# Kernel tuning notes

Measured on AMD Instinct MI355X. Metric: run time of the kernel, lower is better.

The kernel has to match this reference:

```python
"""One inference step of a hybrid diffusion / flow-matching backbone (DEPTH = 2 trunk layers).

Layer 0 (even): one combined input projection feeds two parallel head groups:
  A = differential softmax attention (4 heads, q/k halves of 64 dims, values of 128 dims,
      2-D axial rotary on latent tokens, per-head RMSNorm, (1 - lambda_init) scaling), and
  B = chunked spatial-gating MLP (4 groups x 128 channels, u * (W_s LN(v) + b) within 128-token chunks);
  their outputs are concatenated into one output projection.
Layer 1 (odd): C = short gated convolution y = W_out(B * conv3(C * W_in x)), centred depthwise width 3.
Every layer: adaLN shift/scale/gate from SiLU(c) (latent) or SiLU(c_ctx) (context), DeepNorm post-LN
  x <- LN(alpha * x + gate * f(x * (1 + scale) + shift)), followed by a squared-ReLU MLP (hidden 4*D_MODEL)
  with the same update rule.
Context tokens read only context tokens; latent queries of A attend in one softmax to all context keys
(cached, no position) plus all latent keys (with 2-D rotary). B and C treat context and latent as separate sequences.

Inputs:  x_prompt (BATCH, SEQ, D_MODEL), x_sample (DEC_BATCH, DEC_SEQ, D_MODEL),
         cache_k0 (DEC_BATCH, PAST_LEN, N_HEADS_A, 2, HEAD_DIM_A), cache_v0 (DEC_BATCH, PAST_LEN, N_HEADS_A, V_DIM_A),
         c (DEC_BATCH, D_MODEL), c_ctx (D_MODEL,), then the layer weights.
Outputs: (y_prompt (BATCH, SEQ, D_MODEL), y_sample (DEC_BATCH, DEC_SEQ, D_MODEL),
          new_k0 (BATCH, SEQ, N_HEADS_A, 2, HEAD_DIM_A), new_v0 (BATCH, SEQ, N_HEADS_A, V_DIM_A))
"""
import math
import jax, jax.numpy as jnp
from jax import lax

D_MODEL = 1024
BATCH = 32
SEQ = 256
DEPTH = 2
DEC_BATCH = 4
DEC_SEQ = 4096
PAST_LEN = 256

GRID_W = 64
N_HEADS_A = 4
HEAD_DIM_A = 64
V_DIM_A = 2 * HEAD_DIM_A
QK_WIDTH = N_HEADS_A * 2 * HEAD_DIM_A
WIDTH_A = N_HEADS_A * V_DIM_A
N_GROUPS_B = 4
CHUNK = 128
GROUP_DIM_B = 128
WIDTH_B = N_GROUPS_B * GROUP_DIM_B
IN_WIDTH_0 = 2 * QK_WIDTH + WIDTH_A + 2 * WIDTH_B
MIX_WIDTH_0 = WIDTH_A + WIDTH_B
WIDTH_C = D_MODEL
CONV_W = 3
D_FF = 4 * D_MODEL
ROPE_BASE = 10000.0
ROPE_PAIRS = HEAD_DIM_A // 4
LN_EPS = 1e-5
Q_BLOCK = 128
ALPHA = (2 * DEPTH) ** 0.25
BETA = (8 * DEPTH) ** -0.25
LAMBDA_INIT_0 = 0.8 - 0.6 * math.exp(-0.3 * 0)


def layer_norm(x, g, b):
    xf = x.astype(jnp.float32)
    mu = jnp.mean(xf, -1, keepdims=True)
    var = jnp.mean(jnp.square(xf - mu), -1, keepdims=True)
    return ((xf - mu) * lax.rsqrt(var + LN_EPS)).astype(x.dtype) * g + b


def layer_norm_plain(x):
    xf = x.astype(jnp.float32)
    mu = jnp.mean(xf, -1, keepdims=True)
    var = jnp.mean(jnp.square(xf - mu), -1, keepdims=True)
    return ((xf - mu) * lax.rsqrt(var + LN_EPS)).astype(x.dtype)


def rms_norm(x, g):
    xf = x.astype(jnp.float32)
    return (xf * lax.rsqrt(jnp.mean(jnp.square(xf), -1, keepdims=True) + LN_EPS)).astype(x.dtype) * g


def adaln(cvec, w_mod, b_mod):
    m = jax.nn.silu(cvec) @ w_mod + b_mod
    return [t[:, None, :] for t in jnp.split(m, 6, axis=-1)]


def grid_angles(n):
    rows = n // GRID_W
    row = jnp.repeat(jnp.arange(rows, dtype=jnp.float32), GRID_W)
    col = jnp.tile(jnp.arange(GRID_W, dtype=jnp.float32), rows)
    inv = 1.0 / (ROPE_BASE ** (jnp.arange(ROPE_PAIRS, dtype=jnp.float32) / ROPE_PAIRS))
    return row[:, None] * inv, col[:, None] * inv


def rotate(x, ang):
    cos = jnp.cos(ang)[:, None, None, :].astype(x.dtype)
    sin = jnp.sin(ang)[:, None, None, :].astype(x.dtype)
    x1, x2 = jnp.split(x, 2, axis=-1)
    return jnp.concatenate([x1 * cos - x2 * sin, x1 * sin + x2 * cos], axis=-1)


def axial_rope(x, ang_r, ang_c):
    half = HEAD_DIM_A // 2
    return jnp.concatenate([rotate(x[..., :half], ang_r), rotate(x[..., half:], ang_c)], axis=-1)


def diff_lambda(lq1, lk1, lq2, lk2, lambda_init):
    f = jnp.float32
    return (jnp.exp(jnp.sum(lq1.astype(f) * lk1.astype(f)))
            - jnp.exp(jnp.sum(lq2.astype(f) * lk2.astype(f))) + lambda_init)


def diff_attend(q, k, v, lam):
    s = jnp.einsum('bqhid,bkhid->bhiqk', q, k).astype(jnp.float32) * (HEAD_DIM_A ** -0.5)
    p = jax.nn.softmax(s, axis=-1)
    a = p[:, :, 0] - lam * p[:, :, 1]
    return jnp.einsum('bhqk,bkhv->bqhv', a.astype(v.dtype), v)


def blocked_diff_attend(q, k, v, lam):
    b, n = q.shape[:2]
    nb = n // Q_BLOCK
    qb = jnp.moveaxis(q.reshape(b, nb, Q_BLOCK, N_HEADS_A, 2, HEAD_DIM_A), 1, 0)
    ob = lax.map(lambda qi: diff_attend(qi, k, v, lam), qb)
    return jnp.moveaxis(ob, 0, 1).reshape(b, n, N_HEADS_A, V_DIM_A)


def ab_project(h, w_in):
    b, n, _ = h.shape
    q, k, v, u, g = jnp.split(h @ w_in, [QK_WIDTH, 2 * QK_WIDTH, 2 * QK_WIDTH + WIDTH_A,
                                         2 * QK_WIDTH + WIDTH_A + WIDTH_B], axis=-1)
    return (q.reshape(b, n, N_HEADS_A, 2, HEAD_DIM_A), k.reshape(b, n, N_HEADS_A, 2, HEAD_DIM_A),
            v.reshape(b, n, N_HEADS_A, V_DIM_A), u.reshape(b, n, N_GROUPS_B, GROUP_DIM_B),
            g.reshape(b, n, N_GROUPS_B, GROUP_DIM_B))


def chunk_sgu(u, v, sgu_w, sgu_b):
    b, n = u.shape[:2]
    vc = layer_norm_plain(v).reshape(b, n // CHUNK, CHUNK, N_GROUPS_B, GROUP_DIM_B)
    mixed = jnp.einsum('gpq,bcqgd->bcpgd', sgu_w, vc) + sgu_b.T[None, None, :, :, None]
    return u * mixed.reshape(b, n, N_GROUPS_B, GROUP_DIM_B)


def ab_output(attn, u, g, subln_g, sgu_w, sgu_b, w_out):
    b, n = attn.shape[:2]
    a = rms_norm(attn, subln_g) * (1.0 - LAMBDA_INIT_0)
    s = chunk_sgu(u, g, sgu_w, sgu_b)
    return jnp.concatenate([a.reshape(b, n, WIDTH_A), s.reshape(b, n, WIDTH_B)], axis=-1) @ w_out


def short_conv_mixer(h, w_in, conv_w, w_out):
    bg, cg, xt = jnp.split(h @ w_in, 3, axis=-1)
    z = cg * xt
    n = h.shape[1]
    pad = CONV_W // 2
    zp = jnp.pad(z, ((0, 0), (pad, pad), (0, 0)))
    y = zp[:, 0:n] * conv_w[0]
    for j in range(1, CONV_W):
        y = y + zp[:, j:j + n] * conv_w[j]
    return (bg * y) @ w_out


def sq_relu_mlp(h, w1, w2):
    return jnp.square(jax.nn.relu(h @ w1)) @ w2


def setup_inputs(seed: int = 0) -> dict:
    key = jax.random.key(seed)
    ks = iter(jax.random.split(key, 64))
    f = jnp.float32
    d = D_MODEL

    def nrm(shape, scale):
        return jax.random.normal(next(ks), shape, f) * scale

    return {
        'x_prompt': nrm((BATCH, SEQ, d), 1.0),
        'x_sample': nrm((DEC_BATCH, DEC_SEQ, d), 1.0),
        'cache_k0': nrm((DEC_BATCH, PAST_LEN, N_HEADS_A, 2, HEAD_DIM_A), 1.0),
        'cache_v0': nrm((DEC_BATCH, PAST_LEN, N_HEADS_A, V_DIM_A), 1.0),
        'c': nrm((DEC_BATCH, d), 1.0),
        'c_ctx': nrm((d,), 1.0),
        'w_mod0': nrm((d, 6 * d), d ** -0.5),
        'b_mod0': nrm((6 * d,), 0.02),
        'w_in0': nrm((d, IN_WIDTH_0), d ** -0.5),
        'lambda_q1_0': nrm((HEAD_DIM_A,), 0.1),
        'lambda_k1_0': nrm((HEAD_DIM_A,), 0.1),
        'lambda_q2_0': nrm((HEAD_DIM_A,), 0.1),
        'lambda_k2_0': nrm((HEAD_DIM_A,), 0.1),
        'subln_g0': 1.0 + nrm((V_DIM_A,), 0.02),
        'sgu_w0': nrm((N_GROUPS_B, CHUNK, CHUNK), CHUNK ** -0.5),
        'sgu_b0': 1.0 + nrm((N_GROUPS_B, CHUNK), 0.02),
        'w_out0': nrm((MIX_WIDTH_0, d), BETA * MIX_WIDTH_0 ** -0.5),
        'ln_mix_g0': 1.0 + nrm((d,), 0.02),
        'ln_mix_b0': nrm((d,), 0.02),
        'w_ff1_0': nrm((d, D_FF), d ** -0.5),
        'w_ff2_0': nrm((D_FF, d), BETA * D_FF ** -0.5),
        'ln_ff_g0': 1.0 + nrm((d,), 0.02),
        'ln_ff_b0': nrm((d,), 0.02),
        'w_mod1': nrm((d, 6 * d), d ** -0.5),
        'b_mod1': nrm((6 * d,), 0.02),
        'w_in1': nrm((d, 3 * WIDTH_C), d ** -0.5),
        'conv_w1': nrm((CONV_W, WIDTH_C), CONV_W ** -0.5),
        'w_out1': nrm((WIDTH_C, d), BETA * WIDTH_C ** -0.5),
        'ln_mix_g1': 1.0 + nrm((d,), 0.02),
        'ln_mix_b1': nrm((d,), 0.02),
        'w_ff1_1': nrm((d, D_FF), d ** -0.5),
        'w_ff2_1': nrm((D_FF, d), BETA * D_FF ** -0.5),
        'ln_ff_g1': 1.0 + nrm((d,), 0.02),
        'ln_ff_b1': nrm((d,), 0.02),
    }


def reference(x_prompt, x_sample, cache_k0, cache_v0, c, c_ctx,
              w_mod0, b_mod0, w_in0, lambda_q1_0, lambda_k1_0, lambda_q2_0, lambda_k2_0,
              subln_g0, sgu_w0, sgu_b0, w_out0, ln_mix_g0, ln_mix_b0, w_ff1_0, w_ff2_0,
              ln_ff_g0, ln_ff_b0,
              w_mod1, b_mod1, w_in1, conv_w1, w_out1, ln_mix_g1, ln_mix_b1, w_ff1_1, w_ff2_1,
              ln_ff_g1, ln_ff_b1):
    shared = ((w_mod0, b_mod0, ln_mix_g0, ln_mix_b0, w_ff1_0, w_ff2_0, ln_ff_g0, ln_ff_b0),
              (w_mod1, b_mod1, ln_mix_g1, ln_mix_b1, w_ff1_1, w_ff2_1, ln_ff_g1, ln_ff_b1))
    ang_r, ang_c = grid_angles(x_sample.shape[1])
    xp, xs = x_prompt, x_sample
    new_k0 = new_v0 = None
    for layer in range(DEPTH):
        w_mod, b_mod, g_mix, bt_mix, w_ff1, w_ff2, g_ff, bt_ff = shared[layer]
        sh_p, sc_p, ga_p, shf_p, scf_p, gaf_p = adaln(c_ctx[None, :], w_mod, b_mod)
        sh_s, sc_s, ga_s, shf_s, scf_s, gaf_s = adaln(c, w_mod, b_mod)
        hp = xp * (1.0 + sc_p) + sh_p
        hs = xs * (1.0 + sc_s) + sh_s
        if layer % 2 == 0:
            lam = diff_lambda(lambda_q1_0, lambda_k1_0, lambda_q2_0, lambda_k2_0, LAMBDA_INIT_0)
            qp, kp, vp, up, gp = ab_project(hp, w_in0)
            out_p = ab_output(diff_attend(qp, kp, vp, lam), up, gp, subln_g0, sgu_w0, sgu_b0, w_out0)
            new_k0, new_v0 = kp, vp
            qs, ks_, vs, us, gs = ab_project(hs, w_in0)
            qs = axial_rope(qs, ang_r, ang_c)
            k_all = jnp.concatenate([cache_k0, axial_rope(ks_, ang_r, ang_c)], axis=1)
            v_all = jnp.concatenate([cache_v0, vs], axis=1)
            out_s = ab_output(blocked_diff_attend(qs, k_all, v_all, lam), us, gs,
                              subln_g0, sgu_w0, sgu_b0, w_out0)
        else:
            out_p = short_conv_mixer(hp, w_in1, conv_w1, w_out1)
            out_s = short_conv_mixer(hs, w_in1, conv_w1, w_out1)
        xp = layer_norm(ALPHA * xp + ga_p * out_p, g_mix, bt_mix)
        xs = layer_norm(ALPHA * xs + ga_s * out_s, g_mix, bt_mix)
        fp = sq_relu_mlp(xp * (1.0 + scf_p) + shf_p, w_ff1, w_ff2)
        fs = sq_relu_mlp(xs * (1.0 + scf_s) + shf_s, w_ff1, w_ff2)
        xp = layer_norm(ALPHA * xp + gaf_p * fp, g_ff, bt_ff)
        xs = layer_norm(ALPHA * xs + gaf_s * fs, g_ff, bt_ff)
    return (xp, xs, new_k0, new_v0)
```

## Files before the change

kernel.hip:

```cpp
#include <hip/hip_runtime.h>
#include <hip/hip_cooperative_groups.h>
#include <hip/hip_bf16.h>
#include <cstdio>
#include <cstdint>
namespace cg = cooperative_groups;

#ifndef MK_PER_PHASE
#define MK_PER_PHASE 0
#endif

constexpr int DM = 1024, MP = 8192, MS = 16384, MT = MP + MS;
constexpr int NCOND = 5, MODW = 6 * DM;
constexpr int IN0 = 2560, IN1 = 3072, DFF = 4096;
constexpr float ALPHA_F = 1.4142135623730951f;
constexpr float LN_EPS_F = 1e-5f;
constexpr float LAMBDA_INIT = 0.2f;
constexpr int MHALF = MT / 2;

constexpr size_t WS_MOD  = 0;
constexpr size_t WS_CTL  = 246272;
constexpr size_t WS_CK   = 262144;
constexpr size_t WS_CV   = WS_CK + 1048576;
constexpr size_t WS_WIN0 = WS_CV + 1048576;
constexpr size_t WS_WOUT0 = WS_WIN0 + (size_t)IN0 * DM * 2;
// ... 54 lines not shown
#pragma unroll
        for (int e = 0; e < 4; ++e) inv[e] = __builtin_amdgcn_exp2f(-(float)(4 * fq + e) * (13.287712379549449f / 16.0f));
#pragma unroll
        for (int ai = 0; ai < 2; ++ai)
#pragma unroll
            for (int m = 0; m < 4; ++m) {
                const int row = u.pm * BM + ai * HALF + wr * 64 + m * 16 + fr;
                f32x4 v[2][2];
#pragma unroll
                for (int bj = 0; bj < 2; ++bj) { v[bj][0] = acc[ai][bj][m][0]; v[bj][1] = acc[ai][bj][m][1]; }
                if (rope) {
                    const int tok = (row - MP) & 4095; const float pos = (float)((wc & 1) ? (tok & 63) : (tok >> 6));
                    f32x4 cs, sn;
#pragma unroll
                    for (int e = 0; e < 4; ++e) { const float a = pos * inv[e]; cs[e] = __cosf(a); sn[e] = __sinf(a); }
#pragma unroll
                    for (int bj = 0; bj < 2; ++bj) { const f32x4 x1 = v[bj][0], x2 = v[bj][1]; v[bj][0] = x1 * cs - x2 * sn; v[bj][1] = x1 * sn + x2 * cs; }
                }
                bf16_t* rowp = base + (size_t)row * 512 + colt;
#pragma unroll
                for (int bj = 0; bj < 2; ++bj)
#pragma unroll
                    for (int n = 0; n < 2; ++n) { u32x2 w; w.x = cvt_pk_bf16(v[bj][n][0], v[bj][n][1]); w.y = cvt_pk_bf16(v[bj][n][2], v[bj][n][3]); *(u32x2*)(rowp + bj * HALF + n * 16) = w; }
                if (f32o) { float* fp = f32o + (size_t)row * 512 + colt;
#pragma unroll
                    for (int bj = 0; bj < 2; ++bj)
#pragma unroll
                        for (int n = 0; n < 2; ++n) *(f32x4*)(fp + bj * HALF + n * 16) = v[bj][n]; }
            }
    }
};
struct EpiResid {
    static constexpr bool PERM = true, AFTER_DRAIN = false;
    const float* xp; const float* xs; const bf16_t* xb; bf16_t* yout; const float* gate; int pm_off; float* P; int helper;
    __device__ __forceinline__ void operator()(const f32x4 (&acc)[2][2][4][2], const Unit& u, int wr, int wc, int fr, int fq) const {
        const int pm = u.pm + pm_off; const int cond = pm < MP / 256 ? 0 : 1 + ((pm - MP / 256) >> 4);
        const int col0 = u.pn * BM + wc * 32 + 8 * fq; const float* g = gate + (size_t)cond * MODW + col0;
        f32x4 gv[2][2];
#pragma unroll
        for (int bj = 0; bj < 2; ++bj)
#pragma unroll
            for (int n = 0; n < 2; ++n) gv[bj][n] = *(const f32x4*)(g + bj * HALF + n * 4);
#pragma unroll
        for (int ai = 0; ai < 2; ++ai)
#pragma unroll
            for (int m = 0; m < 4; ++m) {
                const int row = pm * BM + ai * HALF + wr * 64 + m * 16 + fr;
                if (helper) { float* pp = P + (size_t)(row - pm_off * BM) * DM + col0;
#pragma unroll
                    for (int bj = 0; bj < 2; ++bj)
#pragma unroll
                        for (int n = 0; n < 2; ++n) *(f32x4*)(pp + bj * HALF + n * 4) = gv[bj][n] * acc[ai][bj][m][n];
                } else {
                    bf16_t* op = yout + (size_t)row * DM + col0;
#pragma unroll
                    for (int bj = 0; bj < 2; ++bj) { f32x4 x0, x1;
                        if (xb) { const u32x4 w = *(const u32x4*)(xb + (size_t)row * DM + col0 + bj * HALF);
                            x0 = (f32x4){__uint_as_float(w.x << 16), __uint_as_float(w.x & 0xffff0000u), __uint_as_float(w.y << 16), __uint_as_float(w.y & 0xffff0000u)};
                            x1 = (f32x4){__uint_as_float(w.z << 16), __uint_as_float(w.z & 0xffff0000u), __uint_as_float(w.w << 16), __uint_as_float(w.w & 0xffff0000u)};
                        } else { const float* xin = (row < MP ? xp + (size_t)row * DM : xs + (size_t)(row - MP) * DM) + col0 + bj * HALF; x0 = *(const f32x4*)xin; x1 = *(const f32x4*)(xin + 4); }
                        const f32x4 y0 = x0 * ALPHA_F + gv[bj][0] * acc[ai][bj][m][0], y1 = x1 * ALPHA_F + gv[bj][1] * acc[ai][bj][m][1];
                        u32x4 o; o.x = cvt_pk_bf16(y0[0], y0[1]); o.y = cvt_pk_bf16(y0[2], y0[3]); o.z = cvt_pk_bf16(y1[0], y1[1]); o.w = cvt_pk_bf16(y1[2], y1[3]);
                        *(u32x4*)(op + bj * HALF) = o; }
                }
            }
    }
};
template <int ACT> struct EpiAct {
    static constexpr bool PERM = true, AFTER_DRAIN = false;
    bf16_t* O; int ldc;
    __device__ __forceinline__ void operator()(const f32x4 (&acc)[2][2][4][2], const Unit& u, int wr, int wc, int fr, int fq) const {
        const int row0 = u.pm * BM + wr * 64 + fr; const int col0 = u.pn * BM + wc * 32 + 8 * fq;
#pragma unroll
        for (int ai = 0; ai < 2; ++ai)
#pragma unroll
            for (int m = 0; m < 4; ++m) { bf16_t* rowp = O + (size_t)(row0 + ai * HALF + m * 16) * ldc + col0;
#pragma unroll
                for (int bj = 0; bj < 2; ++bj) { f32x4 v0 = acc[ai][bj][m][0], v1 = acc[ai][bj][m][1];
                    if (ACT == 1) { v0 = __builtin_elementwise_max(v0, (f32x4){0.f, 0.f, 0.f, 0.f}); v1 = __builtin_elementwise_max(v1, (f32x4){0.f, 0.f, 0.f, 0.f}); v0 = v0 * v0; v1 = v1 * v1; }
                    u32x4 w; w.x = cvt_pk_bf16(v0[0], v0[1]); w.y = cvt_pk_bf16(v0[2], v0[3]); w.z = cvt_pk_bf16(v1[0], v1[1]); w.w = cvt_pk_bf16(v1[2], v1[3]);
                    *(u32x4*)(rowp + bj * HALF) = w; } }
    }
};

struct SplitOrder {
    int c;
    __device__ __forceinline__ bool next(int i, Unit& u) const {
        if (c < 192) { if (i > 0) return false; StaticOrder s; s.init(MHALF, DM, 192, c); return s.next(0, u); }
        if (i >= 3) return false; const int t = 3 * (c - 192) + i; u.pm = t >> 2; u.pn = t & 3; return true;
    }
    __device__ __forceinline__ void a_ready(const Unit&) const {}
    __device__ __forceinline__ void done(const Unit&) const {}
};
template <class Epi, class Sched, bool ALIGN_EPI = false, bool SP2 = false>
__device__ __forceinline__ void gemm_phase(PG8_LAS unsigned char* lds, const Gemm g, const Sched& S, const Epi& E) {
    const int tid = opaque_tid(), wid = __builtin_amdgcn_readfirstlane(tid >> 6), lane = tid & 63, wr = wid >> 2, wc = wid & 3, fr = lane & 15, fq = lane >> 4;
    const int K = g.ld, nt = g.K / BK;
    unsigned voffA[2], voffB[2];
#pragma unroll
    for (int i = 0; i < 2; ++i) { int R, C; stage_rc(tid * 16 + i * 8192, R, C); const int Rb = Epi::PERM ? ((R & ~31) + perm32(R & 31)) : R;
        voffA[i] = (unsigned)(R * K + C) * 2u; voffB[i] = (unsigned)(Rb * K + C) * 2u; }
    const size_t kstep = (size_t)(BK * 2);
    const size_t hstep = (size_t)HALF * K * 2;
    const size_t tstep = 2 * hstep;
    const unsigned ldsw = (unsigned)wid * 1024u;
    const int aoff = lds_byte(wr * 64 + fr, fq * 8), boff = lds_byte(wc * 32 + fr, fq * 8);
#define PG8_SA(b, h) (((b) * 2 + (h)) * HTB)
#define PG8_SB(b, h) ((4 + (b) * 2 + (h)) * HTB)
#define PG8_STAGE(bufoff, gbase, voff) do { _Pragma("unroll") for (int _i = 0; _i < 2; ++_i) \
        __builtin_amdgcn_global_load_lds((const unsigned*)((const char*)(gbase) + (voff)[_i]), (PG8_LAS unsigned*)(lds + (bufoff) + ldsw + _i * 8192), 16, 0, 0); } while (0)
#define PG8_LDA(dst, b, h) do { _Pragma("unroll") for (int m = 0; m < 4; ++m) _Pragma("unroll") for (int k = 0; k < 2; ++k) dst[m][k] = *(const PG8_LAS bf16x8*)(lds + PG8_SA(b, h) + aoff + m * 2048 + k * 1024); } while (0)
#define PG8_LDB(dst, b, h) do { _Pragma("unroll") for (int n = 0; n < 2; ++n) _Pragma("unroll") for (int k = 0; k < 2; ++k) dst[n][k] = *(const PG8_LAS bf16x8*)(lds + PG8_SB(b, h) + boff + n * 2048 + k * 1024); } while (0)
#define PG8_MMA(ai, bj, At, Bt) do { __builtin_amdgcn_s_setprio(1); _Pragma("unroll") for (int m = 0; m < 4; ++m) _Pragma("unroll") for (int n = 0; n < 2; ++n) _Pragma("unroll") for (int k = 0; k < 2; ++k) \
        acc[ai][bj][m][n] = __builtin_amdgcn_mfma_f32_16x16x32_bf16(Bt[n][k], At[m][k], acc[ai][bj][m][n], 0, 0, 0); __builtin_amdgcn_s_setprio(0); } while (0)
#define PG8_WAIT_V(n) asm volatile("s_waitcnt vmcnt(" #n ")" ::: "memory")
#define PG8_WAIT_L(n) asm volatile("s_waitcnt lgkmcnt(" #n ")" ::: "memory")
#define PG8_BAR __builtin_amdgcn_s_barrier()
#define PG8_SCHED __builtin_amdgcn_sched_barrier(0)
    Unit cur, nxt; int ui = 0;
    if (!S.next(0, cur)) return;
    f32x4 acc[2][2][4][2];
#pragma unroll
    for (int a = 0; a < 2; ++a)
#pragma unroll
        for (int b = 0; b < 2; ++b)
// ... 285 lines not shown
}

__device__ __forceinline__ void xcd_barrier(const XcdBarrier& b) {
    asm volatile("s_waitcnt vmcnt(0)" ::: "memory");
    __syncthreads();
    if (threadIdx.x == 0) {
        unsigned* bar = b.bar;
        __builtin_amdgcn_s_waitcnt(0);
        unsigned nloc = b.st[0], nx = b.st[1];
        if (nloc == 0u) { xcd_barrier_complete(bar, b.x, nloc, nx); b.st[0] = nloc; b.st[1] = nx; }
        const unsigned old = xb_add(&bar[XB_XSUB(b.x)], 1u);
        const unsigned gen = old / nloc;
        if (old + 1u == (gen + 1u) * nloc) {
            __builtin_amdgcn_fence(__ATOMIC_RELEASE, "agent");
            asm volatile("s_waitcnt vmcnt(0)" ::: "memory");
            const unsigned og = xb_add(&bar[XB_TOP], 1u);
            const unsigned tg = og / nx;
            if (og + 1u == (tg + 1u) * nx) xb_add(&bar[XB_TOPGEN], 1u);
            else XB_SPIN(xb_ld(&bar[XB_TOPGEN]) == tg, bar);
            __builtin_amdgcn_fence(__ATOMIC_ACQUIRE, "agent");
            xb_add(&bar[XB_XGEN(b.x)], 1u);
            asm volatile("s_waitcnt vmcnt(0)" ::: "memory");
        } else {
            XB_SPIN(xb_ld(&bar[XB_XGEN(b.x)]) == gen, bar);
            __builtin_amdgcn_fence(__ATOMIC_ACQUIRE, "agent");
            asm volatile("s_waitcnt vmcnt(0)" ::: "memory");
        }
    }
    __syncthreads();
}

struct Args { const float* in[34]; float* out; unsigned char* ws; int ph_lo, ph_hi; };

__device__ __forceinline__ void p0_transpose_item(const float* __restrict__ W, int K, int N, bf16_t* __restrict__ WT, float* scr, int item, int lane) {
    const int nblk = N / 32, kb = item / nblk, nb = item % nblk, k0 = 64 * kb, n0 = 32 * nb;
#pragma unroll 8
    for (int i = 0; i < 32; ++i) { const int kk = 2 * i + (lane >> 5); scr[kk * 33 + (lane & 31)] = W[(size_t)(k0 + kk) * N + n0 + (lane & 31)]; }
    LDS_WAIT(); asm volatile("" ::: "memory");
    const int c = lane & 7;
#pragma unroll
    for (int j = 0; j < 4; ++j) { const int n = (lane >> 3) + 8 * j; const float* s = scr + (8 * c) * 33 + n;
        u32x4v o; o.x = pk2(s[0 * 33], s[1 * 33]); o.y = pk2(s[2 * 33], s[3 * 33]); o.z = pk2(s[4 * 33], s[5 * 33]); o.w = pk2(s[6 * 33], s[7 * 33]);
        *(u32x4v*)(WT + (size_t)(n0 + n) * K + k0 + 8 * c) = o; }
    LDS_WAIT(); asm volatile("" ::: "memory");
}
__device__ __forceinline__ void p0_adaln_item(const Args& a, int item, float* silu_tab  , float* part  , int tid) {
    const int wid = tid >> 6, lane = tid & 63;
    const int layer = item / 48, blk = item % 48, j0 = blk * 128 + 2 * lane;
    const float* wm = a.in[layer ? 23 : 6]; const float* bm = a.in[layer ? 24 : 7];
    for (int i = tid; i < NCOND * DM; i += 512) { const int c = i >> 10, k = i & 1023; const float x = c == 0 ? a.in[5][k] : a.in[4][(c - 1) * DM + k]; silu_tab[i] = x / (1.f + __expf(-x)); }
    __syncthreads();
    f32x2v acc[NCOND];
#pragma unroll
    for (int c = 0; c < NCOND; ++c) acc[c] = (f32x2v){0.f, 0.f};
    const int kb = wid * 128;
    for (int k = kb; k < kb + 128; k += 16) {
        f32x2v w[16];
#pragma unroll
        for (int u = 0; u < 16; ++u) w[u] = *(const f32x2v*)(wm + (size_t)(k + u) * MODW + j0);
#pragma unroll
        for (int u = 0; u < 16; ++u)
#pragma unroll
            for (int c = 0; c < NCOND; ++c) acc[c] += w[u] * silu_tab[c * DM + k + u];
    }
#pragma unroll
    for (int c = 0; c < NCOND; ++c) *(f32x2v*)(part + (wid * NCOND + c) * 128 + 2 * lane) = acc[c];
    __syncthreads();
    float* mod = (float*)(a.ws + WS_MOD) + (size_t)layer * NCOND * MODW;
    for (int o = tid; o < NCOND * 128; o += 512) { const int c = o >> 7, j = o & 127; float s = bm[blk * 128 + j];
#pragma unroll
        for (int w8 = 0; w8 < 8; ++w8) s += part[(w8 * NCOND + c) * 128 + j];
        mod[(size_t)c * MODW + blk * 128 + j] = s; }
    __syncthreads();
}
__device__ __forceinline__ int row_cond(int row) { return row < MP ? 0 : 1 + ((row - MP) >> 12); }
__device__ __forceinline__ const float* x_in_row(const Args& a, int row) { return row < MP ? a.in[0] + (size_t)row * DM : a.in[1] + (size_t)(row - MP) * DM; }

__device__ __forceinline__ void p0_prologue(const Args& a, char* lds) {
    const int tid = opaque_tid(), wid = tid >> 6, lane = tid & 63, G = gridDim.x;
    float* scr = (float*)(lds + wid * 8704);
    if (blockIdx.x < 96) p0_adaln_item(a, blockIdx.x, (float*)(lds + 73728), (float*)(lds + 73728 + 20480), tid);
    const int gw = blockIdx.x * 8 + wid, NGW = G * 8;
    constexpr int I_IN0 = 16 * (IN0 / 32), I_OUT = 16 * 32, I_FF1 = 16 * (DFF / 32), I_FF2 = 64 * 32, I_IN1 = 16 * (IN1 / 32);
    constexpr int NITEMS = I_IN0 + I_OUT + I_FF1 + I_FF2 + I_IN1 + I_OUT + I_FF1 + I_FF2;
    constexpr int PASS1_PER_WAVE = 5;
    const int n_late = (G > 96) ? (G - 96) * 8 : 0, pass1 = n_late * PASS1_PER_WAVE < NITEMS ? n_late * PASS1_PER_WAVE : NITEMS;
#pragma unroll 1
    for (int pass = 0; pass < 2; ++pass) {
        int it0, it1, stride, first;
        if (pass == 0) { it0 = 0; it1 = pass1; stride = n_late; first = (int)blockIdx.x >= 96 ? (gw - 96 * 8) : it1; }
        else { it0 = pass1; it1 = NITEMS; stride = NGW; first = gw; }
        if (stride <= 0) continue;
#pragma unroll 1
        for (int it = it0 + first; it < it1; it += stride) {
        int r = it;
        if (r < I_IN0) { p0_transpose_item(a.in[8], DM, IN0, (bf16_t*)(a.ws + WS_WIN0), scr, r, lane); continue; } r -= I_IN0;
        if (r < I_OUT) { p0_transpose_item(a.in[16], DM, DM, (bf16_t*)(a.ws + WS_WOUT0), scr, r, lane); continue; } r -= I_OUT;
        if (r < I_FF1) { p0_transpose_item(a.in[19], DM, DFF, (bf16_t*)(a.ws + WS_WFF1_0), scr, r, lane); continue; } r -= I_FF1;
        if (r < I_FF2) { p0_transpose_item(a.in[20], DFF, DM, (bf16_t*)(a.ws + WS_WFF2_0), scr, r, lane); continue; } r -= I_FF2;
        if (r < I_IN1) { p0_transpose_item(a.in[25], DM, IN1, (bf16_t*)(a.ws + WS_WIN1), scr, r, lane); continue; } r -= I_IN1;
        if (r < I_OUT) { p0_transpose_item(a.in[27], DM, DM, (bf16_t*)(a.ws + WS_WOUT1), scr, r, lane); continue; } r -= I_OUT;
        if (r < I_FF1) { p0_transpose_item(a.in[30], DM, DFF, (bf16_t*)(a.ws + WS_WFF1_1), scr, r, lane); continue; } r -= I_FF1;
        p0_transpose_item(a.in[31], DFF, DM, (bf16_t*)(a.ws + WS_WFF2_1), scr, r, lane);
            }
    }
    for (int i = blockIdx.x * 512 + tid; i < 2 * 131072 / 2; i += G * 512) {
        const bool isk = i < 65536; const int j = isk ? i : i - 65536;
        const float* src = (isk ? a.in[2] : a.in[3]) + (size_t)j * 8;
        const f32x4v x0 = *(const f32x4v*)src, x1 = *(const f32x4v*)(src + 4);
        u32x4v o; o.x = pk2(x0[0], x0[1]); o.y = pk2(x0[2], x0[3]); o.z = pk2(x1[0], x1[1]); o.w = pk2(x1[2], x1[3]);
        *(u32x4v*)((bf16_t*)(a.ws + (isk ? WS_CK : WS_CV)) + (size_t)j * 8) = o;
    }
    if (blockIdx.x == G - 1 && wid == 7) {
        const float s1 = wave_sum(a.in[9][lane] * a.in[10][lane]), s2 = wave_sum(a.in[11][lane] * a.in[12][lane]);
        if (lane == 0) ((float*)(a.ws + WS_MOD))[2 * NCOND * MODW] = __expf(s1) - __expf(s2) + LAMBDA_INIT;
    }
}
__device__ __forceinline__ void p_modulate0(const Args& a) {
    const int tid = opaque_tid(), wid = tid >> 6, lane = tid & 63;
    const float* mod = (const float*)(a.ws + WS_MOD); bf16_t* HB = (bf16_t*)(a.ws + WS_HB);
    for (int row = blockIdx.x * 8 + wid; row < MT; row += gridDim.x * 8) {
        const float* xr = x_in_row(a, row) + 4 * lane; const float* mc = mod + (size_t)row_cond(row) * MODW + 4 * lane;
        unsigned long long* o8 = (unsigned long long*)(HB + (size_t)row * DM) + lane;
#pragma unroll
        for (int j = 0; j < 4; ++j) { const f32x4v x = *(const f32x4v*)(xr + 256 * j), sh = *(const f32x4v*)(mc + 256 * j), sc = *(const f32x4v*)(mc + DM + 256 * j);
            const f32x4v h = x * (sc + 1.f) + sh; o8[64 * j] = (unsigned long long)pk2(h[0], h[1]) | ((unsigned long long)pk2(h[2], h[3]) << 32); }
    }
}
template <bool WRITE_H>
__device__ __forceinline__ void p_layernorm(const bf16_t* __restrict__ Y, const float* __restrict__ g, const float* __restrict__ b, const float* __restrict__ modn, bf16_t* HB, bf16_t* XB, float* OUT,
                                            int row0, int nrows, const float* __restrict__ P) {
    const int tid = opaque_tid(), wid = tid >> 6, lane = tid & 63;
    for (int row = row0 + blockIdx.x * 8 + wid; row < row0 + nrows; row += gridDim.x * 8) {
        const bf16_t* yr = Y + (size_t)row * DM + 8 * lane; const float* pr = P ? P + (size_t)(row - row0) * DM + 8 * lane : nullptr;
        f32x4v v[4]; float s = 0.f;
#pragma unroll
        for (int j = 0; j < 2; ++j) { const u32x4v w = *(const u32x4v*)(yr + 512 * j);
            v[2 * j] = (f32x4v){bf_lo(w.x), bf_hi(w.x), bf_lo(w.y), bf_hi(w.y)}; v[2 * j + 1] = (f32x4v){bf_lo(w.z), bf_hi(w.z), bf_lo(w.w), bf_hi(w.w)};
            if (pr) { v[2 * j] += *(const f32x4v*)(pr + 512 * j); v[2 * j + 1] += *(const f32x4v*)(pr + 512 * j + 4); } }
#pragma unroll
        for (int j = 0; j < 4; ++j) s += (v[j][0] + v[j][1]) + (v[j][2] + v[j][3]);
        const float mean = wave_sum(s) * (1.f / DM); float s2 = 0.f;
#pragma unroll
        for (int j = 0; j < 4; ++j) { v[j] = v[j] - mean; s2 += (v[j][0] * v[j][0] + v[j][1] * v[j][1]) + (v[j][2] * v[j][2] + v[j][3] * v[j][3]); }
        const float rstd = 1.f / sqrtf(wave_sum(s2) * (1.f / DM) + LN_EPS_F);
        const float* mc = WRITE_H ? modn + (size_t)row_cond(row) * MODW + 8 * lane : nullptr;
#pragma unroll
        for (int j = 0; j < 2; ++j) { const int c = 8 * lane + 512 * j;
            const f32x4v y0 = v[2 * j] * rstd * *(const f32x4v*)(g + c) + *(const f32x4v*)(b + c), y1 = v[2 * j + 1] * rstd * *(const f32x4v*)(g + c + 4) + *(const f32x4v*)(b + c + 4);
            if (XB) { u32x4v o; o.x = pk2(y0[0], y0[1]); o.y = pk2(y0[2], y0[3]); o.z = pk2(y1[0], y1[1]); o.w = pk2(y1[2], y1[3]); *(u32x4v*)(XB + (size_t)row * DM + c) = o; }
            if (OUT) { *(f32x4v*)(OUT + (size_t)row * DM + c) = y0; *(f32x4v*)(OUT + (size_t)row * DM + c + 4) = y1; }
            if (WRITE_H) { const f32x4v h0 = y0 * (*(const f32x4v*)(mc + DM + 512 * j) + 1.f) + *(const f32x4v*)(mc + 512 * j), h1 = y1 * (*(const f32x4v*)(mc + DM + 512 * j + 4) + 1.f) + *(const f32x4v*)(mc + 512 * j + 4);
                u32x4v o; o.x = pk2(h0[0], h0[1]); o.y = pk2(h0[2], h0[3]); o.z = pk2(h1[0], h1[1]); o.w = pk2(h1[2], h1[3]); *(u32x4v*)(HB + (size_t)row * DM + c) = o; } }
    }
}
__device__ __forceinline__ void p_conv(const Args& a) {
    const int tid = opaque_tid(), wid = tid >> 6, lane = tid & 63;
    const bf16_t* R = (const bf16_t*)(a.ws + WS_R1); bf16_t* MIX = (bf16_t*)(a.ws + WS_HB); const float* cw = a.in[26];
    for (int row = blockIdx.x * 8 + wid; row < MT; row += gridDim.x * 8) {
        const int pos = row < MP ? (row & 255) : ((row - MP) & 4095), len = row < MP ? 256 : 4096;
        const bool hasl = pos > 0, hasr = pos < len - 1;
#pragma unroll
        for (int j = 0; j < 2; ++j) {
            const int c8 = (lane + 64 * j) * 8; const bf16_t* p = R + (size_t)row * IN1 + c8;
            const u32x4v bg = *(const u32x4v*)p, c1 = *(const u32x4v*)(p + 1024), x1 = *(const u32x4v*)(p + 2048);
            u32x4v c0 = {0, 0, 0, 0}, x0 = c0, c2 = c0, x2 = c0;
            if (hasl) { c0 = *(const u32x4v*)(p - IN1 + 1024); x0 = *(const u32x4v*)(p - IN1 + 2048); }
            if (hasr) { c2 = *(const u32x4v*)(p + IN1 + 1024); x2 = *(const u32x4v*)(p + IN1 + 2048); }
            const f32x4v w0a = *(const f32x4v*)(cw + c8), w0b = *(const f32x4v*)(cw + c8 + 4), w1a = *(const f32x4v*)(cw + DM + c8), w1b = *(const f32x4v*)(cw + DM + c8 + 4),
                         w2a = *(const f32x4v*)(cw + 2 * DM + c8), w2b = *(const f32x4v*)(cw + 2 * DM + c8 + 4);
            u32x4v o;
#pragma unroll
            for (int e = 0; e < 4; ++e) {
                const float w0l = e < 2 ? w0a[2 * e] : w0b[2 * e - 4], w0h = e < 2 ? w0a[2 * e + 1] : w0b[2 * e - 3];
                const float w1l = e < 2 ? w1a[2 * e] : w1b[2 * e - 4], w1h = e < 2 ? w1a[2 * e + 1] : w1b[2 * e - 3];
                const float w2l = e < 2 ? w2a[2 * e] : w2b[2 * e - 4], w2h = e < 2 ? w2a[2 * e + 1] : w2b[2 * e - 3];
                const float yl = bf_lo(c0[e]) * bf_lo(x0[e]) * w0l + bf_lo(c1[e]) * bf_lo(x1[e]) * w1l + bf_lo(c2[e]) * bf_lo(x2[e]) * w2l;
                const float yh = bf_hi(c0[e]) * bf_hi(x0[e]) * w0h + bf_hi(c1[e]) * bf_hi(x1[e]) * w1h + bf_hi(c2[e]) * bf_hi(x2[e]) * w2h;
                o[e] = pk2(bf_lo(bg[e]) * yl, bf_hi(bg[e]) * yh);
            }
            *(u32x4v*)(MIX + (size_t)row * DM + c8) = o;
        }
    }
}
__device__ __forceinline__ void p_attention(const Args& a, char* lds) {
    const int tid = opaque_tid(), wid = tid >> 6, lane = tid & 63, r32 = lane & 31, hi = lane >> 5;
    const bf16_t* QB = (const bf16_t*)(a.ws + WS_R1); const bf16_t* KB = QB + (size_t)MT * 512; const bf16_t* VB = KB + (size_t)MT * 512;
    const bf16_t* CK = (const bf16_t*)(a.ws + WS_CK); const bf16_t* CV = (const bf16_t*)(a.ws + WS_CV);
    bf16_t* MIX = (bf16_t*)(a.ws + WS_HB);
    const float lam = ((const float*)(a.ws + WS_MOD))[2 * NCOND * MODW];
    float* o0s = a.out + (((size_t)blockIdx.x * 8 + wid) * 64 + lane) * 64;
    const float* subg = a.in[13];
    for (int ui = blockIdx.x; ui < 256 + 128; ui += gridDim.x) {
        int qrow0, h, ncache, NT; const bf16_t *Kc, *Vc, *Kn, *Vn;
        if (ui < 256) {
            const int xcd = ui & 7, slot = ui >> 3, bh = xcd * 2 + (slot >> 4), qb = slot & 15, b = bh >> 2; h = bh & 3;
            qrow0 = MP + b * 4096 + qb * 256; ncache = 4; NT = 68;
            Kc = CK + (size_t)(b * 256) * 512; Vc = CV + (size_t)(b * 256) * 512; Kn = KB + (size_t)(MP + b * 4096) * 512; Vn = VB + (size_t)(MP + b * 4096) * 512;
        } else { const int p = ui - 256, b = p >> 2; h = p & 3; qrow0 = b * 256; ncache = 0; NT = 4;
            Kn = KB + (size_t)(b * 256) * 512; Vn = VB + (size_t)(b * 256) * 512; Kc = Kn; Vc = Vn; }
        const bf16_t* Qw = QB + (size_t)(qrow0 + wid * 32 + r32) * 512 + h * 128 + hi * 8;
        f32x16 o[4];
        att::attn_half(o, Qw, Kc + h * 128, Vc + h * 128, Kn + h * 128, Vn + h * 128, ncache, NT, lds);
        { float* op = o0s; asm volatile("" : "+v"(op));
#pragma unroll
        for (int d = 0; d < 4; ++d)
#pragma unroll
            for (int r4 = 0; r4 < 4; ++r4) *(f32x4v*)(op + d * 16 + r4 * 4) = (f32x4v){o[d][4 * r4], o[d][4 * r4 + 1], o[d][4 * r4 + 2], o[d][4 * r4 + 3]}; }
        att::attn_half(o, Qw + 64, Kc + h * 128 + 64, Vc + h * 128, Kn + h * 128 + 64, Vn + h * 128, ncache, NT, lds);
        float ss[16];
#pragma unroll
// ... 85 lines not shown
    cg::grid_group grid = cg::this_grid();
    volatile LAS unsigned* MISC = (volatile LAS unsigned*)(glds + 131072);
    if (threadIdx.x < 16) MISC[threadIdx.x] = 0u;
    __syncthreads();
    unsigned* const barw = (unsigned*)(a.ws + WS_CTL);
    XcdBarrier xbar; xbar.bar = barw; xbar.x = 0; xbar.st = nullptr;
    const int lo = a.ph_lo, hi = a.ph_hi, G = gridDim.x, bx = blockIdx.x;
    float* const mod = (float*)(a.ws + WS_MOD);
    bf16_t* const YB = (bf16_t*)a.out;
    bf16_t* const XB = YB + (size_t)MT * DM;
    bf16_t* const HB = (bf16_t*)(a.ws + WS_HB);
    bf16_t* const R1 = (bf16_t*)(a.ws + WS_R1);
#define IN(k) (lo <= (k) && (k) < hi)
#define SEAM(k) do { if (IN(k) && IN((k) + 1)) { xcd_barrier(xbar); if ((PROBE_REP >> 20) & 1) xcd_barrier(xbar); } } while (0)
    int ph = 0;
    for (int rep = 0; rep < NREP(0); ++rep) { if (PM(0) && IN(ph)) p0_prologue(a, lds); __syncthreads(); }
    if (IN(ph) && bx == 0) for (int i = threadIdx.x; i < XCD_BAR_WORDS; i += 512) __hip_atomic_store(barw + i, 0u, __ATOMIC_RELAXED, __HIP_MEMORY_SCOPE_AGENT);
    if (IN(ph) && IN(ph + 1)) { grid.sync();
        xbar = xcd_barrier_post(barw, MISC + 8); }
    ++ph;
    for (int rep = 0; rep < NREP(1); ++rep) if (PM(1) && IN(ph)) p_modulate0(a);
    SEAM(ph); ++ph;
#pragma unroll 1
    for (int layer = 0; layer < 2; ++layer) {
        const float* lmod = mod + (size_t)layer * NCOND * MODW;
        const bf16_t* w_in = (const bf16_t*)(a.ws + (layer ? WS_WIN1 : WS_WIN0)); const bf16_t* w_out = (const bf16_t*)(a.ws + (layer ? WS_WOUT1 : WS_WOUT0));
        const bf16_t* w_ff1 = (const bf16_t*)(a.ws + (layer ? WS_WFF1_1 : WS_WFF1_0)); const bf16_t* w_ff2 = (const bf16_t*)(a.ws + (layer ? WS_WFF2_1 : WS_WFF2_0));
        const float* g_mix = a.in[layer ? 28 : 17]; const float* b_mix = a.in[layer ? 29 : 18]; const float* g_ff = a.in[layer ? 32 : 21]; const float* b_ff = a.in[layer ? 33 : 22];
        for (int rep = 0; rep < NREP(2); ++rep) if (IN(ph)) {
            if (PM(2) && layer == 0) { pg8::Gemm g{HB, w_in, MT, IN0, DM, DM}; pg8::StaticOrder S; S.init(MT, IN0, G, bx);
                pg8::EpiInProj0 E{R1, a.out + (size_t)MT * DM, a.out + (size_t)MT * DM + (size_t)MP * 512};
                pg8::gemm_phase<pg8::EpiInProj0, pg8::StaticOrder, true, true>(glds, g, S, E);
            } else if (PM(3) && layer == 1) { pg8::Gemm g{HB, w_in, MT, IN1, DM, DM}; pg8::StaticOrder S; S.init(MT, IN1, G, bx);
                pg8::EpiAct<0> E{R1, IN1};
                pg8::gemm_phase<pg8::EpiAct<0>, pg8::StaticOrder, true, true>(glds, g, S, E); }
        }
        SEAM(ph); ++ph;
        if (IN(ph)) { if (layer == 0) { for (int rep = 0; rep < NREP(4); ++rep) { if (PM(4)) p_attention(a, lds); } for (int rep = 0; rep < NREP(5); ++rep) { if (PM(5)) p_sgu(a, lds); } } else for (int rep = 0; rep < NREP(6); ++rep) { if (PM(6)) p_conv(a); } }
        SEAM(ph); ++ph;
        if (PM(7) && IN(ph)) { pg8::Gemm g{HB, w_out, MT, DM, DM, DM}; pg8::StaticOrder S; S.init(MT, DM, G, bx);
            pg8::EpiResid E{a.in[0], a.in[1], layer == 0 ? nullptr : XB, YB, lmod + 2 * DM, 0, nullptr, 0};
            pg8::gemm_phase<pg8::EpiResid, pg8::StaticOrder, true, true>(glds, g, S, E); }
        SEAM(ph); ++ph;
        if (PM(8) && IN(ph)) p_layernorm<true>(YB, g_mix, b_mix, lmod + 3 * DM, HB, XB, nullptr, 0, MT, nullptr);
        SEAM(ph); ++ph;
        float* const Pbuf = (float*)(a.ws + WS_R1 + (size_t)MHALF * DFF * 2);
        const float* const modnext = layer == 0 ? mod + (size_t)NCOND * MODW : nullptr;
        bf16_t* const Y2 = layer == 0 ? YB : HB;
#pragma unroll 1
        for (int half = 0; half < 2; ++half) {
            if (IN(ph)) {
                if (half == 1 && PM(11)) {
                    if (layer == 0) p_layernorm<true>(Y2, g_ff, b_ff, modnext, HB, XB, nullptr, 0, MHALF, Pbuf); else p_layernorm<false>(Y2, g_ff, b_ff, nullptr, nullptr, nullptr, a.out, 0, MHALF, Pbuf); }
                for (int rep = 0; rep < NREP(9); ++rep) if (PM(9)) { pg8::Gemm g{HB + (size_t)half * MHALF * DM, w_ff1, MHALF, DFF, DM, DM}; pg8::StaticOrder S; S.init(MHALF, DFF, G, bx);
                    pg8::EpiAct<1> E{R1, DFF};
                    pg8::gemm_phase<pg8::EpiAct<1>, pg8::StaticOrder, true, true>(glds, g, S, E); }
            }
            SEAM(ph); ++ph;
            if (PM(10) && IN(ph)) { const int helper = bx >= 192; const int koff = helper ? 3072 : 0;
                pg8::Gemm g{R1 + koff, w_ff2 + koff, MHALF, DM, helper ? 1024 : 3072, DFF}; pg8::SplitOrder S{bx};
                pg8::EpiResid E{nullptr, nullptr, XB, Y2, lmod + 5 * DM, half * (MHALF / 256), Pbuf, helper};
                pg8::gemm_phase<pg8::EpiResid, pg8::SplitOrder, true, true>(glds, g, S, E); }
            SEAM(ph); ++ph;
        }
        if (PM(11) && IN(ph)) { if (layer == 0) p_layernorm<true>(Y2, g_ff, b_ff, modnext, HB, XB, nullptr, MHALF, MHALF, Pbuf); else p_layernorm<false>(Y2, g_ff, b_ff, nullptr, nullptr, nullptr, a.out, MHALF, MHALF, Pbuf); }
        if (layer == 0) SEAM(ph);
        ++ph;
    }
#undef IN
#undef SEAM
}

extern "C" void kernel_launch(void* const* d_in, const int* in_sizes, int n_in, void* d_out, int out_size, void* d_ws, size_t ws_size, hipStream_t stream) {
    static int ready = 0;
    if (ready == 0) {
        if (n_in != 34 || ws_size < WS_END) { fprintf(stderr, "kernel_launch: built for 34 inputs and >= %zu bytes of workspace; got n_in %d ws %zu\n", (size_t)WS_END, n_in, ws_size); ready = -1; return; }
        if (hipFuncSetAttribute((const void*)mega_fwd, hipFuncAttributeMaxDynamicSharedMemorySize, LDS_BYTES) != hipSuccess) { fprintf(stderr, "kernel_launch: hipFuncSetAttribute failed\n"); ready = -1; return; }
        int dev = 0, cus = 0, per_cu = 0;
        hipGetDevice(&dev); hipDeviceGetAttribute(&cus, hipDeviceAttributeMultiprocessorCount, dev);
// ... 18 lines not shown
```

Before: 1.905 ms.

## Fuse C*x gating into layer-1 in-projection epilogue and store split-K partials in bf16

The layer-1 input-projection weight rows are permuted at transpose time so that each output tile holds matching C and x columns. The GEMM epilogue then multiplies them and writes the product Z, plus B separately, to compact buffers. The conv phase reads only B and Z, one 1024-wide row instead of the 3072-wide row, which cuts its memory traffic. The FF2 split-K helper partials are also stored as bf16 instead of fp32, halving that scratch traffic at some cost in precision of the residual partial sum.

```diff
diff --git a/kernel.hip b/kernel.hip
--- a/kernel.hip
+++ b/kernel.hip
@@ -110,7 +110,7 @@
 };
 struct EpiResid {
     static constexpr bool PERM = true, AFTER_DRAIN = false;
-    const float* xp; const float* xs; const bf16_t* xb; bf16_t* yout; const float* gate; int pm_off; float* P; int helper;
+    const float* xp; const float* xs; const bf16_t* xb; bf16_t* yout; const float* gate; int pm_off; bf16_t* P; int helper;
     __device__ __forceinline__ void operator()(const f32x4 (&acc)[2][2][4][2], const Unit& u, int wr, int wc, int fr, int fq) const {
         const int pm = u.pm + pm_off; const int cond = pm < MP / 256 ? 0 : 1 + ((pm - MP / 256) >> 4);
         const int col0 = u.pn * BM + wc * 32 + 8 * fq; const float* g = gate + (size_t)cond * MODW + col0;
@@ -124,11 +124,11 @@
 #pragma unroll
             for (int m = 0; m < 4; ++m) {
                 const int row = pm * BM + ai * HALF + wr * 64 + m * 16 + fr;
-                if (helper) { float* pp = P + (size_t)(row - pm_off * BM) * DM + col0;
-#pragma unroll
-                    for (int bj = 0; bj < 2; ++bj)
-#pragma unroll
-                        for (int n = 0; n < 2; ++n) *(f32x4*)(pp + bj * HALF + n * 4) = gv[bj][n] * acc[ai][bj][m][n];
+                if (helper) { bf16_t* pp = P + (size_t)(row - pm_off * BM) * DM + col0;
+#pragma unroll
+                    for (int bj = 0; bj < 2; ++bj) { const f32x4 p0 = gv[bj][0] * acc[ai][bj][m][0], p1 = gv[bj][1] * acc[ai][bj][m][1];
+                        u32x4 o; o.x = cvt_pk_bf16(p0[0], p0[1]); o.y = cvt_pk_bf16(p0[2], p0[3]); o.z = cvt_pk_bf16(p1[0], p1[1]); o.w = cvt_pk_bf16(p1[2], p1[3]);
+                        *(u32x4*)(pp + bj * HALF) = o; }
                 } else {
                     bf16_t* op = yout + (size_t)row * DM + col0;
 #pragma unroll
@@ -169,6 +169,31 @@
     }
     __device__ __forceinline__ void a_ready(const Unit&) const {}
     __device__ __forceinline__ void done(const Unit&) const {}
+};
+
+struct EpiInProj1 {
+    static constexpr bool PERM = true, AFTER_DRAIN = false;
+    bf16_t* BG; bf16_t* Z;
+    __device__ __forceinline__ void operator()(const f32x4 (&acc)[2][2][4][2], const Unit& u, int wr, int wc, int fr, int fq) const {
+        const int row0 = u.pm * BM + wr * 64 + fr;
+        if (u.pn < 4) { const int col0 = u.pn * BM + wc * 32 + 8 * fq;
+#pragma unroll
+            for (int ai = 0; ai < 2; ++ai)
+#pragma unroll
+                for (int m = 0; m < 4; ++m) { bf16_t* rowp = BG + (size_t)(row0 + ai * HALF + m * 16) * DM + col0;
+#pragma unroll
+                    for (int bj = 0; bj < 2; ++bj) { const f32x4 v0 = acc[ai][bj][m][0], v1 = acc[ai][bj][m][1];
+                        u32x4 w; w.x = cvt_pk_bf16(v0[0], v0[1]); w.y = cvt_pk_bf16(v0[2], v0[3]); w.z = cvt_pk_bf16(v1[0], v1[1]); w.w = cvt_pk_bf16(v1[2], v1[3]);
+                        *(u32x4*)(rowp + bj * HALF) = w; } }
+        } else { const int col0 = (u.pn - 4) * HALF + wc * 32 + 8 * fq;
+#pragma unroll
+            for (int ai = 0; ai < 2; ++ai)
+#pragma unroll
+                for (int m = 0; m < 4; ++m) { const f32x4 v0 = acc[ai][0][m][0] * acc[ai][1][m][0], v1 = acc[ai][0][m][1] * acc[ai][1][m][1];
+                    u32x4 w; w.x = cvt_pk_bf16(v0[0], v0[1]); w.y = cvt_pk_bf16(v0[2], v0[3]); w.z = cvt_pk_bf16(v1[0], v1[1]); w.w = cvt_pk_bf16(v1[2], v1[3]);
+                    *(u32x4*)(Z + (size_t)(row0 + ai * HALF + m * 16) * DM + col0) = w; }
+        }
+    }
 };
 template <class Epi, class Sched, bool ALIGN_EPI = false, bool SP2 = false>
 __device__ __forceinline__ void gemm_phase(PG8_LAS unsigned char* lds, const Gemm g, const Sched& S, const Epi& E) {
@@ -520,6 +545,8 @@
 
 struct Args { const float* in[34]; float* out; unsigned char* ws; int ph_lo, ph_hi; };
 
+__device__ __forceinline__ int in1_row(int n) { if (n < 1024) return n; const int j = (n - 1024) & 1023, t = j >> 7, i = j & 127; return 1024 + 256 * t + (n >= 2048 ? 128 : 0) + i; }
+template <bool MAP1 = false>
 __device__ __forceinline__ void p0_transpose_item(const float* __restrict__ W, int K, int N, bf16_t* __restrict__ WT, float* scr, int item, int lane) {
     const int nblk = N / 32, kb = item / nblk, nb = item % nblk, k0 = 64 * kb, n0 = 32 * nb;
 #pragma unroll 8
@@ -529,7 +556,7 @@
 #pragma unroll
     for (int j = 0; j < 4; ++j) { const int n = (lane >> 3) + 8 * j; const float* s = scr + (8 * c) * 33 + n;
         u32x4v o; o.x = pk2(s[0 * 33], s[1 * 33]); o.y = pk2(s[2 * 33], s[3 * 33]); o.z = pk2(s[4 * 33], s[5 * 33]); o.w = pk2(s[6 * 33], s[7 * 33]);
-        *(u32x4v*)(WT + (size_t)(n0 + n) * K + k0 + 8 * c) = o; }
+        *(u32x4v*)(WT + (size_t)(MAP1 ? in1_row(n0 + n) : n0 + n) * K + k0 + 8 * c) = o; }
     LDS_WAIT(); asm volatile("" ::: "memory");
 }
 __device__ __forceinline__ void p0_adaln_item(const Args& a, int item, float* silu_tab  , float* part  , int tid) {
@@ -586,7 +613,7 @@
         if (r < I_OUT) { p0_transpose_item(a.in[16], DM, DM, (bf16_t*)(a.ws + WS_WOUT0), scr, r, lane); continue; } r -= I_OUT;
         if (r < I_FF1) { p0_transpose_item(a.in[19], DM, DFF, (bf16_t*)(a.ws + WS_WFF1_0), scr, r, lane); continue; } r -= I_FF1;
         if (r < I_FF2) { p0_transpose_item(a.in[20], DFF, DM, (bf16_t*)(a.ws + WS_WFF2_0), scr, r, lane); continue; } r -= I_FF2;
-        if (r < I_IN1) { p0_transpose_item(a.in[25], DM, IN1, (bf16_t*)(a.ws + WS_WIN1), scr, r, lane); continue; } r -= I_IN1;
+        if (r < I_IN1) { p0_transpose_item<true>(a.in[25], DM, IN1, (bf16_t*)(a.ws + WS_WIN1), scr, r, lane); continue; } r -= I_IN1;
         if (r < I_OUT) { p0_transpose_item(a.in[27], DM, DM, (bf16_t*)(a.ws + WS_WOUT1), scr, r, lane); continue; } r -= I_OUT;
         if (r < I_FF1) { p0_transpose_item(a.in[30], DM, DFF, (bf16_t*)(a.ws + WS_WFF1_1), scr, r, lane); continue; } r -= I_FF1;
         p0_transpose_item(a.in[31], DFF, DM, (bf16_t*)(a.ws + WS_WFF2_1), scr, r, lane);
@@ -617,15 +644,15 @@
 }
 template <bool WRITE_H>
 __device__ __forceinline__ void p_layernorm(const bf16_t* __restrict__ Y, const float* __restrict__ g, const float* __restrict__ b, const float* __restrict__ modn, bf16_t* HB, bf16_t* XB, float* OUT,
-                                            int row0, int nrows, const float* __restrict__ P) {
+                                            int row0, int nrows, const bf16_t* __restrict__ P) {
     const int tid = opaque_tid(), wid = tid >> 6, lane = tid & 63;
     for (int row = row0 + blockIdx.x * 8 + wid; row < row0 + nrows; row += gridDim.x * 8) {
-        const bf16_t* yr = Y + (size_t)row * DM + 8 * lane; const float* pr = P ? P + (size_t)(row - row0) * DM + 8 * lane : nullptr;
+        const bf16_t* yr = Y + (size_t)row * DM + 8 * lane; const bf16_t* pr = P ? P + (size_t)(row - row0) * DM + 8 * lane : nullptr;
         f32x4v v[4]; float s = 0.f;
 #pragma unroll
         for (int j = 0; j < 2; ++j) { const u32x4v w = *(const u32x4v*)(yr + 512 * j);
             v[2 * j] = (f32x4v){bf_lo(w.x), bf_hi(w.x), bf_lo(w.y), bf_hi(w.y)}; v[2 * j + 1] = (f32x4v){bf_lo(w.z), bf_hi(w.z), bf_lo(w.w), bf_hi(w.w)};
-            if (pr) { v[2 * j] += *(const f32x4v*)(pr + 512 * j); v[2 * j + 1] += *(const f32x4v*)(pr + 512 * j + 4); } }
+            if (pr) { const u32x4v q = *(const u32x4v*)(pr + 512 * j); v[2 * j] += (f32x4v){bf_lo(q.x), bf_hi(q.x), bf_lo(q.y), bf_hi(q.y)}; v[2 * j + 1] += (f32x4v){bf_lo(q.z), bf_hi(q.z), bf_lo(q.w), bf_hi(q.w)}; } }
 #pragma unroll
         for (int j = 0; j < 4; ++j) s += (v[j][0] + v[j][1]) + (v[j][2] + v[j][3]);
         const float mean = wave_sum(s) * (1.f / DM); float s2 = 0.f;
@@ -644,17 +671,17 @@
 }
 __device__ __forceinline__ void p_conv(const Args& a) {
     const int tid = opaque_tid(), wid = tid >> 6, lane = tid & 63;
-    const bf16_t* R = (const bf16_t*)(a.ws + WS_R1); bf16_t* MIX = (bf16_t*)(a.ws + WS_HB); const float* cw = a.in[26];
+    const bf16_t* BG = (const bf16_t*)(a.ws + WS_R1); const bf16_t* Z = BG + (size_t)MT * DM; bf16_t* MIX = (bf16_t*)(a.ws + WS_HB); const float* cw = a.in[26];
     for (int row = blockIdx.x * 8 + wid; row < MT; row += gridDim.x * 8) {
         const int pos = row < MP ? (row & 255) : ((row - MP) & 4095), len = row < MP ? 256 : 4096;
         const bool hasl = pos > 0, hasr = pos < len - 1;
 #pragma unroll
         for (int j = 0; j < 2; ++j) {
-            const int c8 = (lane + 64 * j) * 8; const bf16_t* p = R + (size_t)row * IN1 + c8;
-            const u32x4v bg = *(const u32x4v*)p, c1 = *(const u32x4v*)(p + 1024), x1 = *(const u32x4v*)(p + 2048);
-            u32x4v c0 = {0, 0, 0, 0}, x0 = c0, c2 = c0, x2 = c0;
-            if (hasl) { c0 = *(const u32x4v*)(p - IN1 + 1024); x0 = *(const u32x4v*)(p - IN1 + 2048); }
-            if (hasr) { c2 = *(const u32x4v*)(p + IN1 + 1024); x2 = *(const u32x4v*)(p + IN1 + 2048); }
+            const int c8 = (lane + 64 * j) * 8; const bf16_t* p = Z + (size_t)row * DM + c8;
+            const u32x4v bg = *(const u32x4v*)(BG + (size_t)row * DM + c8), z1 = *(const u32x4v*)p;
+            u32x4v z0 = {0, 0, 0, 0}, z2 = z0;
+            if (hasl) z0 = *(const u32x4v*)(p - DM);
+            if (hasr) z2 = *(const u32x4v*)(p + DM);
             const f32x4v w0a = *(const f32x4v*)(cw + c8), w0b = *(const f32x4v*)(cw + c8 + 4), w1a = *(const f32x4v*)(cw + DM + c8), w1b = *(const f32x4v*)(cw + DM + c8 + 4),
                          w2a = *(const f32x4v*)(cw + 2 * DM + c8), w2b = *(const f32x4v*)(cw + 2 * DM + c8 + 4);
             u32x4v o;
@@ -663,8 +690,8 @@
                 const float w0l = e < 2 ? w0a[2 * e] : w0b[2 * e - 4], w0h = e < 2 ? w0a[2 * e + 1] : w0b[2 * e - 3];
                 const float w1l = e < 2 ? w1a[2 * e] : w1b[2 * e - 4], w1h = e < 2 ? w1a[2 * e + 1] : w1b[2 * e - 3];
                 const float w2l = e < 2 ? w2a[2 * e] : w2b[2 * e - 4], w2h = e < 2 ? w2a[2 * e + 1] : w2b[2 * e - 3];
-                const float yl = bf_lo(c0[e]) * bf_lo(x0[e]) * w0l + bf_lo(c1[e]) * bf_lo(x1[e]) * w1l + bf_lo(c2[e]) * bf_lo(x2[e]) * w2l;
-                const float yh = bf_hi(c0[e]) * bf_hi(x0[e]) * w0h + bf_hi(c1[e]) * bf_hi(x1[e]) * w1h + bf_hi(c2[e]) * bf_hi(x2[e]) * w2h;
+                const float yl = bf_lo(z0[e]) * w0l + bf_lo(z1[e]) * w1l + bf_lo(z2[e]) * w2l;
+                const float yh = bf_hi(z0[e]) * w0h + bf_hi(z1[e]) * w1h + bf_hi(z2[e]) * w2h;
                 o[e] = pk2(bf_lo(bg[e]) * yl, bf_hi(bg[e]) * yh);
             }
             *(u32x4v*)(MIX + (size_t)row * DM + c8) = o;
@@ -816,8 +843,8 @@
                 pg8::EpiInProj0 E{R1, a.out + (size_t)MT * DM, a.out + (size_t)MT * DM + (size_t)MP * 512};
                 pg8::gemm_phase<pg8::EpiInProj0, pg8::StaticOrder, true, true>(glds, g, S, E);
             } else if (PM(3) && layer == 1) { pg8::Gemm g{HB, w_in, MT, IN1, DM, DM}; pg8::StaticOrder S; S.init(MT, IN1, G, bx);
-                pg8::EpiAct<0> E{R1, IN1};
-                pg8::gemm_phase<pg8::EpiAct<0>, pg8::StaticOrder, true, true>(glds, g, S, E); }
+                pg8::EpiInProj1 E{R1, R1 + (size_t)MT * DM};
+                pg8::gemm_phase<pg8::EpiInProj1, pg8::StaticOrder, true, true>(glds, g, S, E); }
         }
         SEAM(ph); ++ph;
         if (IN(ph)) { if (layer == 0) { for (int rep = 0; rep < NREP(4); ++rep) { if (PM(4)) p_attention(a, lds); } for (int rep = 0; rep < NREP(5); ++rep) { if (PM(5)) p_sgu(a, lds); } } else for (int rep = 0; rep < NREP(6); ++rep) { if (PM(6)) p_conv(a); } }
@@ -828,7 +855,7 @@
         SEAM(ph); ++ph;
         if (PM(8) && IN(ph)) p_layernorm<true>(YB, g_mix, b_mix, lmod + 3 * DM, HB, XB, nullptr, 0, MT, nullptr);
         SEAM(ph); ++ph;
-        float* const Pbuf = (float*)(a.ws + WS_R1 + (size_t)MHALF * DFF * 2);
+        bf16_t* const Pbuf = (bf16_t*)(a.ws + WS_R1 + (size_t)MHALF * DFF * 2);
         const float* const modnext = layer == 0 ? mod + (size_t)NCOND * MODW : nullptr;
         bf16_t* const Y2 = layer == 0 ? YB : HB;
 #pragma unroll 1
```

Result: faster. 1.838 ms (-3.5%).
